# Kernel optimization log

Measured on AMD Instinct MI355X. Metric: run time of the kernel, lower is better.

## Reference

```python
import jax, jax.numpy as jnp
from jax import lax

D_MODEL = 2048
BATCH = 1
SEQ = 8192
DEPTH = 4

GRID_W = 64
CTX_LEN = 256
RMS_EPS = 1e-6
N_BRANCH = 3
BRANCH_WIDTH = D_MODEL // 2

A_HEAD_DIM = 64
A_HEADS = BRANCH_WIDTH // A_HEAD_DIM
A_WIDTH = A_HEADS * A_HEAD_DIM
LORA_W = 96
LORA_A = 96
LORA_G = 256
GN_EPS = 64e-5
RWKV_COLS = 3 * A_WIDTH + 2 * LORA_W + 2 * LORA_A + LORA_G

QK_NOPE = 128
QK_ROPE = 64
V_DIM = 128
B_HEADS = BRANCH_WIDTH // V_DIM
Q_LORA = 448
KV_LORA = 128
MLA_COLS = Q_LORA + KV_LORA + QK_ROPE
MLA_SCALE = (QK_NOPE + QK_ROPE) ** -0.5
ROPE_BASE = 10000.0

C_HEAD_DIM = 64
C_HEADS = BRANCH_WIDTH // C_HEAD_DIM
C_WIDTH = C_HEADS * C_HEAD_DIM
WIN_ROWS = 8
WIN_COLS = 16
NA_COLS = 3 * C_WIDTH
NA_SCALE = C_HEAD_DIM ** -0.5

GATE_COLS = N_BRANCH * D_MODEL
IN_COLS = RWKV_COLS + MLA_COLS + NA_COLS + GATE_COLS
D_FF = 4 * D_MODEL
Q_BLOCK = 128


def split_cols(u, sizes):
    out, start = [], 0
    for s in sizes:
        out.append(u[..., start:start + s])
        start += s
    return out


def rms_norm(x, g):
    xf = x.astype(jnp.float32)
    y = xf * lax.rsqrt(jnp.mean(xf * xf, axis=-1, keepdims=True) + RMS_EPS)
    return (y * g.astype(jnp.float32)).astype(x.dtype)


def modulate(h, shift, scale):
    return h * (1.0 + scale) + shift


def sq_relu_mlp(h, w1, w2):
    return jnp.square(jax.nn.relu(h @ w1)) @ w2


def axial_angles(seq):
    t = jnp.arange(seq)
    row = (t // GRID_W).astype(jnp.float32)
    col = (t % GRID_W).astype(jnp.float32)
    n_freq = QK_ROPE // 4
    inv = ROPE_BASE ** (-jnp.arange(n_freq, dtype=jnp.float32) / n_freq)
    return row[:, None] * inv[None, :], col[:, None] * inv[None, :]


def rotate_half(x, ang):
    n = x.shape[-1] // 2
    cos, sin = jnp.cos(ang).astype(x.dtype), jnp.sin(ang).astype(x.dtype)
    x1, x2 = x[..., :n], x[..., n:]
    return jnp.concatenate([x1 * cos - x2 * sin, x1 * sin + x2 * cos], axis=-1)


def rope_2d(x, ang_row, ang_col):
    h = QK_ROPE // 2
    return jnp.concatenate([rotate_half(x[..., :h], ang_row), rotate_half(x[..., h:], ang_col)], axis=-1)


def blocked_attention(q, k, v, scale):
    B, Tq, H, dq = q.shape
    nb = Tq // Q_BLOCK
    qb = jnp.moveaxis(q.reshape(B, nb, Q_BLOCK, H, dq), 1, 0)

    def one_block(qi):
        s = jnp.einsum("bqhd,bkhd->bhqk", qi, k).astype(jnp.float32) * scale
        p = jax.nn.softmax(s, axis=-1).astype(v.dtype)
        return jnp.einsum("bhqk,bkhd->bqhd", p, v)

    o = lax.map(one_block, qb)
    return jnp.moveaxis(o, 0, 1).reshape(B, Tq, H * v.shape[-1])


def dw_conv3(u, w):
    up = jnp.pad(u, ((0, 0), (1, 1), (0, 0)))
    return w[0] * up[:, :-2] + w[1] * up[:, 1:-1] + w[2] * up[:, 2:]


def heads_a(t):
    return t.reshape(*t.shape[:-1], A_HEADS, A_HEAD_DIM)


def rwkv_prepare(u, lp):
    B, T, _ = u.shape
    f32 = jnp.float32
    u = dw_conv3(u, lp["rwkv_conv"])
    r, k, v, wd, ad, gd = split_cols(u, (A_WIDTH, A_WIDTH, A_WIDTH, 2 * LORA_W, 2 * LORA_A, LORA_G))
    wd = wd.reshape(B, T, 2, LORA_W)
    ad = ad.reshape(B, T, 2, LORA_A)
    z = (lp["rwkv_w0"] + jnp.einsum("btzl,zlc->btzc", jnp.tanh(wd), lp["rwkv_w_up"])).astype(f32)
    decay = jnp.exp(-jnp.exp(-jax.nn.softplus(-z) - 0.5))
    a = jax.nn.sigmoid((lp["rwkv_a0"] + jnp.einsum("btzl,zlc->btzc", ad, lp["rwkv_a_up"])).astype(f32))
    kf = k.astype(f32)
    kk = heads_a(kf * lp["rwkv_k_k"].astype(f32))
    kk = kk / jnp.maximum(jnp.sqrt(jnp.sum(kk * kk, axis=-1, keepdims=True)), 1e-12)
    k_dir = kf[:, :, None, :] * (1.0 + (a - 1.0) * lp["rwkv_k_a"].astype(f32))
    return {"r": heads_a(r.astype(f32)), "k": heads_a(k_dir), "v": heads_a(v.astype(f32)),
            "kk": kk, "w": heads_a(decay), "a": heads_a(a), "gd": gd}


def rwkv7_scan(s0, p, d, reverse, with_outputs):
    w, k, a = p["w"][:, :, d], p["k"][:, :, d], p["a"][:, :, d]
    kk, v = p["kk"], p["v"]
    xs = (w, k, v, kk, kk * a) + ((p["r"],) if with_outputs else ())
    xs = tuple(jnp.moveaxis(t, 1, 0) for t in xs)

    def step(S, inp):
        w_t, k_t, v_t, kk_t, b_t = inp[:5]
        sa = jnp.einsum("bhvk,bhk->bhv", S, kk_t)
        S = S * w_t[:, :, None, :] - sa[..., None] * b_t[:, :, None, :] + v_t[..., None] * k_t[:, :, None, :]
        y = jnp.einsum("bhvk,bhk->bhv", S, inp[5]) if with_outputs else None
        return S, y

    s_fin, ys = lax.scan(step, s0, xs, reverse=reverse)
    return s_fin, (jnp.moveaxis(ys, 0, 1) if with_outputs else None)


def rwkv_readout(y, p, lp):
    B, T = y.shape[:2]
    mu = jnp.mean(y, axis=-1, keepdims=True)
    var = jnp.mean(jnp.square(y - mu), axis=-1, keepdims=True)
    yn = ((y - mu) * lax.rsqrt(var + GN_EPS)).reshape(B, T, A_WIDTH) * lp["rwkv_ln_g"] + lp["rwkv_ln_b"]
    k_mean = 0.5 * (p["k"][:, :, 0] + p["k"][:, :, 1])
    bonus = (jnp.sum(p["r"] * k_mean * lp["rwkv_r_k"], axis=-1, keepdims=True) * p["v"]).reshape(B, T, A_WIDTH)
    g = jax.nn.sigmoid(p["gd"]) @ lp["rwkv_g_up"]
    return (yn + bonus) * g


def rwkv_mixer(u, u_c, lp, need_ctx_out):
    p, pc = rwkv_prepare(u, lp), rwkv_prepare(u_c, lp)
    s0 = jnp.zeros((u.shape[0], A_HEADS, A_HEAD_DIM, A_HEAD_DIM), jnp.float32)
    ys, ys_c = [], []
    for d, reverse in enumerate((False, True)):
        s_ctx, y_c = rwkv7_scan(s0, pc, d, reverse, need_ctx_out)
        _, y_l = rwkv7_scan(s_ctx, p, d, reverse, True)
        ys.append(y_l)
        ys_c.append(y_c)
    out = rwkv_readout(ys[0] + ys[1], p, lp).astype(u.dtype)
    out_c = rwkv_readout(ys_c[0] + ys_c[1], pc, lp).astype(u.dtype) if need_ctx_out else None
    return out, out_c


def mla_queries(u, lp, ang_row, ang_col, rotate):
    B, T, _ = u.shape
    q = (rms_norm(u[..., :Q_LORA], lp["mla_q_norm_g"]) @ lp["mla_w_uq"]).reshape(B, T, B_HEADS, QK_NOPE + QK_ROPE)
    if rotate:
        q = jnp.concatenate([q[..., :QK_NOPE], rope_2d(q[..., QK_NOPE:], ang_row[:, None], ang_col[:, None])], axis=-1)
    return q


def mla_keys(u, lp, ang_row, ang_col, rotate):
    B, T, _ = u.shape
    _, kvd, kr = split_cols(u, (Q_LORA, KV_LORA, QK_ROPE))
    kv = (rms_norm(kvd, lp["mla_kv_norm_g"]) @ lp["mla_w_ukv"]).reshape(B, T, B_HEADS, QK_NOPE + V_DIM)
    k_pe = rope_2d(kr, ang_row, ang_col) if rotate else kr
    k = jnp.concatenate([kv[..., :QK_NOPE], jnp.broadcast_to(k_pe[:, :, None, :], (B, T, B_HEADS, QK_ROPE))], axis=-1)
    return k, kv[..., QK_NOPE:]


def mla_mixer(u, u_c, lp, ang_row, ang_col, need_ctx_out):
    k_c, v_c = mla_keys(u_c, lp, None, None, False)
    k_l, v_l = mla_keys(u, lp, ang_row, ang_col, True)
    q_l = mla_queries(u, lp, ang_row, ang_col, True)
    k_all = jnp.concatenate([k_c, k_l], axis=1)
    v_all = jnp.concatenate([v_c, v_l], axis=1)
    out = blocked_attention(q_l, k_all, v_all, MLA_SCALE)
    out_c = blocked_attention(mla_queries(u_c, lp, None, None, False), k_c, v_c, MLA_SCALE) if need_ctx_out else None
    return out, out_c


def na_mixer(u, u_c, rpb, need_ctx_out):
    B, T, _ = u.shape
    L = u_c.shape[1]
    rows = T // GRID_W
    wr = min(WIN_ROWS, rows)
    q, k, v = [t.reshape(B, rows, GRID_W, C_HEADS, C_HEAD_DIM) for t in split_cols(u, (C_WIDTH,) * 3)]
    qc, kc, vc = [t.reshape(B, L, C_HEADS, C_HEAD_DIM) for t in split_cols(u_c, (C_WIDTH,) * 3)]
    cols = jnp.arange(GRID_W)
    col_idx = jnp.clip(cols - WIN_COLS // 2, 0, GRID_W - WIN_COLS)[:, None] + jnp.arange(WIN_COLS)
    rpb_cols = rpb[:, :, col_idx - cols[:, None] + WIN_COLS - 1]
    n_win = wr * WIN_COLS

    def one_row(i):
        r0 = jnp.clip(i - wr // 2, 0, rows - wr)
        q_i = lax.dynamic_index_in_dim(q, i, axis=1, keepdims=False)
        k_win = lax.dynamic_slice_in_dim(k, r0, wr, axis=1)[:, :, col_idx]
        v_win = lax.dynamic_slice_in_dim(v, r0, wr, axis=1)[:, :, col_idx]
        bias = jnp.take(rpb_cols, r0 + jnp.arange(wr) - i + WIN_ROWS - 1, axis=1)
        s_win = (jnp.einsum("bqhd,brqchd->bhqrc", q_i, k_win).astype(jnp.float32) * NA_SCALE
                 + jnp.transpose(bias, (0, 2, 1, 3))[None].astype(jnp.float32))
        s_ctx = jnp.einsum("bqhd,bkhd->bhqk", q_i, kc).astype(jnp.float32) * NA_SCALE
        s = jnp.concatenate([s_win.reshape(B, C_HEADS, GRID_W, n_win), s_ctx], axis=-1)
        p = jax.nn.softmax(s, axis=-1).astype(v.dtype)
        p_win = p[..., :n_win].reshape(B, C_HEADS, GRID_W, wr, WIN_COLS)
        return (jnp.einsum("bhqrc,brqchd->bqhd", p_win, v_win)
                + jnp.einsum("bhqk,bkhd->bqhd", p[..., n_win:], vc))

    o = lax.map(one_row, jnp.arange(rows))
    out = jnp.moveaxis(o, 0, 1).reshape(B, T, C_WIDTH)
    out_c = blocked_attention(qc, kc, vc, NA_SCALE) if need_ctx_out else None
    return out, out_c


def merge_branches(ys, ug, w_branch, w_out):
    gates = jax.nn.sigmoid(ug.astype(jnp.float32)).astype(ug.dtype)
    merged = gates[..., :D_MODEL] * (ys[0] @ w_branch[0])
    for i in range(1, N_BRANCH):
        merged = merged + gates[..., i * D_MODEL:(i + 1) * D_MODEL] * (ys[i] @ w_branch[i])
    return merged @ w_out


def token_mixers(h, hc, lp, ang_row, ang_col, need_ctx_out):
    sizes = (RWKV_COLS, MLA_COLS, NA_COLS, GATE_COLS)
    ua, ub, uc, ug = split_cols(h @ lp["w_in"], sizes)
    ua_c, ub_c, uc_c, ug_c = split_cols(hc @ lp["w_in"], sizes)
    ya, ya_c = rwkv_mixer(ua, ua_c, lp, need_ctx_out)
    yb, yb_c = mla_mixer(ub, ub_c, lp, ang_row, ang_col, need_ctx_out)
    yc, yc_c = na_mixer(uc, uc_c, lp["na_rpb"], need_ctx_out)
    out = merge_branches((ya, yb, yc), ug, lp["w_branch"], lp["w_out"])
# ... rest of the reference not shown
```

## Files before the change

kernel.hip:

```cpp
#include <hip/hip_runtime.h>
#include <cstdio>
#include <cstdint>

#define LAS __attribute__((address_space(3)))
typedef unsigned short bf16_t;
typedef short bf16x8 __attribute__((ext_vector_type(8)));
typedef short bf16x4 __attribute__((ext_vector_type(4)));
typedef float f32x4 __attribute__((ext_vector_type(4)));
typedef float f32x2 __attribute__((ext_vector_type(2)));
typedef unsigned u32x4 __attribute__((ext_vector_type(4)));
typedef unsigned u32x2 __attribute__((ext_vector_type(2)));

constexpr int D = 2048, SEQ = 8192, CTXL = 256, MROWS = SEQ + CTXL, DEPTH = 4, GRIDW = 64;
constexpr int IN_COLS = 13568, RWKV_COLS = 3712, MLA_OFF = 3712, NA_OFF = 4352, GATE_OFF = 7424, DFF = 8192;
constexpr int AW = 1024;
constexpr int QLORA = 448, KVLORA = 128, QKROPE = 64, QKNOPE = 128, VDIM = 128, BHEADS = 8, QHD = 192;
constexpr float RMS_EPS = 1e-6f, GN_EPS = 64e-5f;
constexpr float LOG2E = 1.4426950408889634f;

constexpr size_t al256(size_t x) { return (x + 255) & ~(size_t)255; }
constexpr size_t WS_CTL = 0;
constexpr size_t CTL_BYTES = 65536;
constexpr size_t WS_MOD = WS_CTL + CTL_BYTES;
constexpr size_t WS_LBIAS = al256(WS_MOD + (size_t)DEPTH * 2 * 6 * D * 4);
// ... 612 lines not shown
    __syncthreads();
    for (int i = F.tid; i < 3 * RWKV_COLS / 4; i += NTHREADS) *(LAS f32x4*)(cw + 4 * i) = *(const f32x4*)(conv + 4 * i);
    __syncthreads();
    for (int row = F.bid * 8 + F.wave; row < MROWS; row += F.nb * 8) {
        const bool lat = row < SEQ; const int rr = lat ? row : row - SEQ, slen = lat ? SEQ : CTXL;
        const bool hp = rr > 0, hn = rr < slen - 1;
        const bf16_t* uc = U + (size_t)row * IN_COLS;
        u32x4 wc_[8], wp_[8], wn_[8];
#pragma unroll
        for (int it = 0; it < 8; ++it) {
            const int gi = it * 64 + F.lane, col = (gi < RWKV_COLS / 8 ? gi : 0) * 8;
            wc_[it] = *(const u32x4*)(uc + col);
            wp_[it] = hp ? *(const u32x4*)(uc - IN_COLS + col) : zero4;
            wn_[it] = hn ? *(const u32x4*)(uc + IN_COLS + col) : zero4;
        }
        asm volatile("" ::: "memory");
#pragma unroll
        for (int it = 0; it < 8; ++it) {
            const int gi = it * 64 + F.lane;
            if (gi < RWKV_COLS / 8) {
                const int col = gi * 8;
                float c[8], p[8], n[8], o[8]; unpack8(wc_[it], c); unpack8(wp_[it], p); unpack8(wn_[it], n);
                const f32x4 k0a = *(const LAS f32x4*)(cw + col), k0b = *(const LAS f32x4*)(cw + col + 4);
                const f32x4 k1a = *(const LAS f32x4*)(cw + RWKV_COLS + col), k1b = *(const LAS f32x4*)(cw + RWKV_COLS + col + 4);
                const f32x4 k2a = *(const LAS f32x4*)(cw + 2 * RWKV_COLS + col), k2b = *(const LAS f32x4*)(cw + 2 * RWKV_COLS + col + 4);
#pragma unroll
                for (int j = 0; j < 4; ++j) { o[j] = k0a[j] * p[j] + k1a[j] * c[j] + k2a[j] * n[j]; o[4 + j] = k0b[j] * p[4 + j] + k1b[j] * c[4 + j] + k2b[j] * n[4 + j]; }
                if (it < 6) {
                    float* dst = (it < 2 ? Rf : (it < 4 ? Kf : Vf)) + (size_t)row * AW + (it & 1) * 512 + F.lane * 8;
                    *(f32x4*)dst = (f32x4){o[0], o[1], o[2], o[3]}; *(f32x4*)(dst + 4) = (f32x4){o[4], o[5], o[6], o[7]};
                } else if (col < 3264) {
                    const int d = (col - 3072) >= 96 ? 1 : 0, cc = (col - 3072) - 96 * d;
#pragma unroll
                    for (int j = 0; j < 8; ++j) o[j] = tanhf(o[j]);
                    *(u32x4*)(LA + ((size_t)d * MROWS + row) * 256 + cc) = pack8(o);
                } else if (col < 3456) {
                    const int d = (col - 3264) >= 96 ? 1 : 0, cc = (col - 3264) - 96 * d;
                    *(u32x4*)(LA + ((size_t)(2 + d) * MROWS + row) * 256 + cc) = pack8(o);
                } else {
#pragma unroll
                    for (int j = 0; j < 8; ++j) o[j] = sigmoidf_(o[j]);
                    *(u32x4*)(LA + ((size_t)4 * MROWS + row) * 256 + (col - 3456)) = pack8(o);
                }
            }
        }
        {
            float x[8]; float ss = 0.f;
            if (F.lane < 56) { unpack8(*(const u32x4*)(uc + MLA_OFF + F.lane * 8), x);
#pragma unroll
                for (int j = 0; j < 8; ++j) ss += x[j] * x[j]; }
            ss = wave_sum(ss, F.lane);
            const float rstd = rsqrtf(ss * (1.0f / QLORA) + RMS_EPS);
            if (F.lane < 56) {
#pragma unroll
                for (int j = 0; j < 8; ++j) x[j] = x[j] * rstd * qg[F.lane * 8 + j];
                *(u32x4*)(QL + (size_t)row * 512 + F.lane * 8) = pack8(x);
            }
            float y[8]; float s2 = 0.f;
            if (F.lane < 16) { unpack8(*(const u32x4*)(uc + MLA_OFF + QLORA + F.lane * 8), y);
#pragma unroll
                for (int j = 0; j < 8; ++j) s2 += y[j] * y[j]; }
            s2 = wave_sum(s2, F.lane);
            const float rstd2 = rsqrtf(s2 * (1.0f / KVLORA) + RMS_EPS);
            if (F.lane < 16) {
#pragma unroll
                for (int j = 0; j < 8; ++j) y[j] = y[j] * rstd2 * kvg[F.lane * 8 + j];
                *(u32x4*)(KVL + (size_t)row * 256 + F.lane * 8) = pack8(y);
            }
        }
        {
            const float xv = bf2f(uc[MLA_OFF + QLORA + KVLORA + F.lane]);
            const float pv = shx(xv, 16, F.lane);
            float o = xv;
            if (lat) {
                const int ai = (F.lane < 32 ? 0 : 16) + (F.lane & 15);
                const float cs = rope[((size_t)row * 32 + ai) * 2], sn = rope[((size_t)row * 32 + ai) * 2 + 1];
                o = ((F.lane & 16) == 0) ? (xv * cs - pv * sn) : (pv * sn + xv * cs);
            }
            const bf16_t ob = f2bf(o);
#pragma unroll
            for (int hh = 0; hh < 8; ++hh) KC[(size_t)row * 1536 + hh * 192 + 128 + F.lane] = ob;
        }
    }
}

constexpr int SC_TC = 32;
constexpr int SC_STEP_FLOATS = 6 * 64;
constexpr int SC_BUF_BYTES = SC_TC * SC_STEP_FLOATS * 4;
constexpr int SC_CS_OFF = 2 * SC_BUF_BYTES;
constexpr int SC_Y_OFF = SC_CS_OFF + 2 * SC_TC * 2 * 4;

__device__ __forceinline__ float dpp_allsum16(float x) {
    x += __int_as_float(__builtin_amdgcn_update_dpp(0, __float_as_int(x), 0xB1, 0xF, 0xF, true));
    x += __int_as_float(__builtin_amdgcn_update_dpp(0, __float_as_int(x), 0x4E, 0xF, 0xF, true));
    x += __int_as_float(__builtin_amdgcn_update_dpp(0, __float_as_int(x), 0x141, 0xF, 0xF, true));
    x += __int_as_float(__builtin_amdgcn_update_dpp(0, __float_as_int(x), 0x140, 0xF, 0xF, true));
    return x;
}

__device__ __forceinline__ int scan_row(int dir, int s) {
    if (dir == 0) return s < CTXL ? SEQ + s : s - CTXL;
    return s < CTXL ? SEQ + (CTXL - 1) - s : (SEQ - 1) - (s - CTXL);
}

__device__ __forceinline__ void readout_phase(const Frame& F, int l) {
    unsigned char* ws = F.ws;
    const float* Rf = (const float*)(ws + WS_RF); const float* Kf = (const float*)(ws + WS_KF); const float* Vf = (const float*)(ws + WS_VF);
    const float* A0 = (const float*)(ws + WS_AD); const float* A1 = A0 + (size_t)MROWS * AW;
    const float* Y0 = (const float*)(ws + WS_Y); const float* Y1 = Y0 + (size_t)MROWS * AW;
    const float* G = (const float*)(ws + WS_G);
    bf16_t* YC = (bf16_t*)(ws + WS_YCAT);
    const float* lng = F.in[I_LNG] + (size_t)l * AW; const float* lnb = F.in[I_LNB] + (size_t)l * AW;
    const float* ka = F.in[I_KA] + (size_t)l * AW; const float* rk = F.in[I_RK] + (size_t)l * AW;
    for (int it = F.bid * 8 + F.wave; it < MROWS * 16; it += F.nb * 8) {
        const int row = it >> 4, head = it & 15, c = head * 64 + F.lane;
        const size_t o = (size_t)row * AW + c;
        const float y = Y0[o] + Y1[o];
        const float mu = wave_sum(y, F.lane) * (1.0f / 64.0f);
        const float dv = y - mu;
        const float var = wave_sum(dv * dv, F.lane) * (1.0f / 64.0f);
        const float yn = dv * rsqrtf(var + GN_EPS) * lng[c] + lnb[c];
        const float k = Kf[o], kac = ka[c];
        const float kmean = 0.5f * (k * (1.0f + (sigmoidf_(A0[o]) - 1.0f) * kac) + k * (1.0f + (sigmoidf_(A1[o]) - 1.0f) * kac));
        const float bsum = wave_sum(Rf[o] * kmean * rk[c], F.lane);
        const float outv = (yn + bsum * Vf[o]) * G[o];
        YC[(size_t)row * 3072 + c] = f2bf(outv);
    }
}

constexpr float NEG_BIG = -1.0e30f;
__device__ __forceinline__ float fexp2(float x) { return __builtin_amdgcn_exp2f(x); }
__device__ __forceinline__ bf16x8 tr_pair(const LAS unsigned char* p0, const LAS unsigned char* p1) {
    const bf16x4 a = __builtin_amdgcn_ds_read_tr16_b64_v4i16((LAS bf16x4*)p0), b = __builtin_amdgcn_ds_read_tr16_b64_v4i16((LAS bf16x4*)p1);
    return (bf16x8){a[0], a[1], a[2], a[3], b[0], b[1], b[2], b[3]};
}
template <int NKS> __device__ __forceinline__ void sm_update(f32x4 (&s)[NKS], float& m, float& l, float& alpha, int lane, float sc) {
    float mx = fmaxf(fmaxf(s[0][0], s[0][1]), fmaxf(s[0][2], s[0][3]));
#pragma unroll
    for (int k = 1; k < NKS; ++k) mx = fmaxf(fmaxf(mx, s[k][0]), fmaxf(fmaxf(s[k][1], s[k][2]), s[k][3]));
    mx = rows_max(mx);
    const float mn = fmaxf(m, mx * sc); alpha = fexp2(m - mn); m = mn;
    float sum = 0.f;
#pragma unroll
    for (int k = 0; k < NKS; ++k) {
#pragma unroll
        for (int j = 0; j < 4; ++j) { const float p = fexp2(__builtin_fmaf(s[k][j], sc, -mn)); s[k][j] = p; sum += p; } }
    l = l * alpha + sum;
}
__device__ __forceinline__ bf16x8 pack_p(const f32x4 a, const f32x4 b) {
    u32x4 w; w.x = cvt_pk_bf16(a[0], a[1]); w.y = cvt_pk_bf16(a[2], a[3]); w.z = cvt_pk_bf16(b[0], b[1]); w.w = cvt_pk_bf16(b[2], b[3]);
    return __builtin_bit_cast(bf16x8, w);
}

constexpr int MA_KSTR = 416, MA_VSTR = 288, MA_KBUF = 64 * MA_KSTR, MA_VBUF = 64 * MA_VSTR;
constexpr int MA_K_OFF = 0, MA_V_OFF = 3 * MA_KBUF;
static_assert(MA_V_OFF + 3 * MA_VBUF <= LDS_BAR_OFF - 64, "MLA LDS map");

__device__ __forceinline__ void mla_unit(const Frame& F, int h, int q0, int key0, int ntiles) {
    unsigned char* ws = F.ws;
    const bf16_t* Q = (const bf16_t*)(ws + WS_Q); const bf16_t* KC = (const bf16_t*)(ws + WS_KC); const bf16_t* VC = (const bf16_t*)(ws + WS_VC);
    const float* rope = (const float*)(ws + WS_ROPE);
    bf16_t* YC = (bf16_t*)(ws + WS_YCAT);
    const int qi = F.lane & 15, g = F.lane >> 4;
    constexpr float SC = 0.07216878364870322f * LOG2E;
    bf16x8 Qf[2][6];
#pragma unroll
    for (int qs = 0; qs < 2; ++qs) {
        const int qr = q0 + F.wave * 32 + qs * 16 + qi;
        const bf16_t* qp = Q + (size_t)qr * 1536 + h * QHD;
#pragma unroll
        for (int kk = 0; kk < 4; ++kk) Qf[qs][kk] = *(const bf16x8*)(qp + 32 * kk + 8 * g);
#pragma unroll
        for (int kk = 4; kk < 6; ++kk) {
            const int d0 = 32 * kk + 8 * g;
            const u32x4 own = *(const u32x4*)(qp + d0);
            if (qr < SEQ) {
                const u32x4 par = *(const u32x4*)(qp + d0 + ((g < 2) ? 16 : -16));
                float xo[8], xp[8], o[8]; unpack8(own, xo); unpack8(par, xp);
                const float* rp = rope + ((size_t)qr * 32 + (kk - 4) * 16 + 8 * (g & 1)) * 2;
#pragma unroll
                for (int j = 0; j < 8; ++j) { const float cs = rp[2 * j], sn = rp[2 * j + 1]; o[j] = (g < 2) ? (xo[j] * cs - xp[j] * sn) : (xp[j] * sn + xo[j] * cs); }
                Qf[qs][kk] = __builtin_bit_cast(bf16x8, pack8(o));
            } else Qf[qs][kk] = __builtin_bit_cast(bf16x8, own);
        }
    }
    f32x4 O[2][8];
#pragma unroll
    for (int qs = 0; qs < 2; ++qs)
#pragma unroll
        for (int dt = 0; dt < 8; ++dt) O[qs][dt] = zero4v();
    float m[2] = {NEG_BIG, NEG_BIG}, l[2] = {0.f, 0.f};
    unsigned ko[4], vo[3];
#pragma unroll
    for (int i = 0; i < 4; ++i) { const int sl = ((i < 3) ? (F.wave + 8 * i) : (24 + (F.wave & 1))) * 64 + F.lane, key = sl / 26, part = sl - key * 26;
        ko[i] = (unsigned)((key0 + key) * 1536 + h * 192 + ((part < 24) ? part : 0) * 8) * 2u; }
#pragma unroll
    for (int i = 0; i < 3; ++i) { const int sl = ((i < 2) ? (F.wave + 8 * i) : (16 + (F.wave & 1))) * 64 + F.lane, key = sl / 18, part = sl - key * 18;
        vo[i] = (unsigned)((key0 + key) * 1024 + h * 128 + ((part < 16) ? part : 0) * 8) * 2u; }
    const __amdgpu_buffer_rsrc_t rK = __builtin_amdgcn_make_buffer_rsrc((void*)KC, 0, 0x7ffffff0, 0x00020000), rV = __builtin_amdgcn_make_buffer_rsrc((void*)VC, 0, 0x7ffffff0, 0x00020000);
#define MLA_DMA(t_, slot_) do { const int ks_ = (t_) * (64 * 1536 * 2), vs_ = (t_) * (64 * 1024 * 2);        \
        LAS unsigned char* kb_ = F.lds + MA_K_OFF + (slot_) * MA_KBUF; LAS unsigned char* vb_ = F.lds + MA_V_OFF + (slot_) * MA_VBUF; \
        _Pragma("unroll") for (int i = 0; i < 3; ++i) __builtin_amdgcn_raw_ptr_buffer_load_lds(rK, (LAS void*)(kb_ + (F.wave + 8 * i) * 1024), 16, ko[i], ks_, 0, 0); \
        if (F.wave >= 6) __builtin_amdgcn_raw_ptr_buffer_load_lds(rK, (LAS void*)(kb_ + (24 + (F.wave & 1)) * 1024), 16, ko[3], ks_, 0, 0); \
        _Pragma("unroll") for (int i = 0; i < 2; ++i) __builtin_amdgcn_raw_ptr_buffer_load_lds(rV, (LAS void*)(vb_ + (F.wave + 8 * i) * 1024), 16, vo[i], vs_, 0, 0); \
        if (F.wave == 4 || F.wave == 5) __builtin_amdgcn_raw_ptr_buffer_load_lds(rV, (LAS void*)(vb_ + (16 + (F.wave & 1)) * 1024), 16, vo[2], vs_, 0, 0); } while (0)
    __syncthreads();
    MLA_DMA(0, 0); MLA_DMA(1, 1);
    asm volatile("s_waitcnt vmcnt(0)" ::: "memory");
    lds_barrier();
    const int krd = qi * MA_KSTR + 16 * g;
    const int vrd = (4 * g + (qi >> 2)) * MA_VSTR + (qi & 3) * 8;
    f32x4 s[2][4];
#define MLA_H1(slot_) do { const LAS unsigned char* kb = F.lds + MA_K_OFF + (slot_) * MA_KBUF; \
        _Pragma("unroll") for (int ks = 0; ks < 4; ++ks) { s[0][ks] = zero4v(); s[1][ks] = zero4v(); \
            _Pragma("unroll") for (int kk = 0; kk < 6; ++kk) { const bf16x8 kf = *(const LAS bf16x8*)(kb + krd + ks * 16 * MA_KSTR + kk * 64); \
                s[0][ks] = __builtin_amdgcn_mfma_f32_16x16x32_bf16(kf, Qf[0][kk], s[0][ks], 0, 0, 0); \
                s[1][ks] = __builtin_amdgcn_mfma_f32_16x16x32_bf16(kf, Qf[1][kk], s[1][ks], 0, 0, 0); } } } while (0)
#define MLA_H2(slot_) do { const LAS unsigned char* vb = F.lds + MA_V_OFF + (slot_) * MA_VBUF; \
        bf16x8 P[2][2]; \
        _Pragma("unroll") for (int qs = 0; qs < 2; ++qs) { \
            float alpha; sm_update<4>(s[qs], m[qs], l[qs], alpha, F.lane, SC); \
            if (__builtin_amdgcn_ballot_w64(alpha != 1.0f) != 0ull) {        \
                _Pragma("unroll") for (int dt = 0; dt < 8; ++dt) O[qs][dt] = O[qs][dt] * alpha; } \
            P[qs][0] = pack_p(s[qs][0], s[qs][1]); P[qs][1] = pack_p(s[qs][2], s[qs][3]); } \
        _Pragma("unroll") for (int kst = 0; kst < 2; ++kst) { \
            _Pragma("unroll") for (int dt = 0; dt < 8; ++dt) { const LAS unsigned char* vp = vb + vrd + kst * 32 * MA_VSTR + dt * 32; \
                const bf16x8 vf = tr_pair(vp, vp + 16 * MA_VSTR); \
                O[0][dt] = __builtin_amdgcn_mfma_f32_16x16x32_bf16(vf, P[0][kst], O[0][dt], 0, 0, 0); \
                O[1][dt] = __builtin_amdgcn_mfma_f32_16x16x32_bf16(vf, P[1][kst], O[1][dt], 0, 0, 0); } } } while (0)
    int sc = 0, sn2 = 2;
    for (int t = 0; t < ntiles; ++t) {
        if (t + 2 < ntiles) MLA_DMA(t + 2, sn2);
        MLA_H1(sc);
        MLA_H2(sc);
        if (t + 2 < ntiles) { if (F.wave < 4) asm volatile("s_waitcnt vmcnt(5)" ::: "memory"); else asm volatile("s_waitcnt vmcnt(6)" ::: "memory"); }
        else asm volatile("s_waitcnt vmcnt(0)" ::: "memory");
        lds_barrier();
        sc = (sc == 2) ? 0 : sc + 1; sn2 = (sn2 == 2) ? 0 : sn2 + 1;
    }
#undef MLA_H1
#undef MLA_H2
#undef MLA_DMA
#pragma unroll
    for (int qs = 0; qs < 2; ++qs) {
        const float lt = rows_sum(l[qs]);
        const float inv = 1.0f / lt;
        const int qr = q0 + F.wave * 32 + qs * 16 + qi;
        bf16_t* op = YC + (size_t)qr * 3072 + 1024 + h * VDIM + 4 * g;
#pragma unroll
        for (int dt = 0; dt < 8; ++dt) { const f32x4 o = O[qs][dt] * inv; u32x2 w; w.x = cvt_pk_bf16(o[0], o[1]); w.y = cvt_pk_bf16(o[2], o[3]); *(u32x2*)(op + dt * 16) = w; }
    }
}

constexpr int NA_KSTR = 288, NA_VSTR = 288, NA_KBUF = 64 * NA_KSTR, NA_VBUF = 64 * NA_VSTR;
constexpr int NA_K_OFF = 0, NA_V_OFF = 3 * NA_KBUF, NA_RPB_OFF = NA_V_OFF + 3 * NA_VBUF;
static_assert(NA_RPB_OFF + 4096 <= LDS_BAR_OFF - 64, "NA LDS map");

__device__ __forceinline__ void na_unit(const Frame& F, int l, int gi, int hp) {
    unsigned char* ws = F.ws;
    const bf16_t* U = (const bf16_t*)(ws + WS_U);
    bf16_t* YC = (bf16_t*)(ws + WS_YCAT);
    const int qi = F.lane & 15, g = F.lane >> 4, g4 = F.wave & 3, hh = F.wave >> 2, h = hp * 2 + hh;
    const bool lat = gi < 128;
    const int r0 = lat ? min(max(gi - 4, 0), 120) : 0;
    const int np = lat ? 12 : 4;
    const int qr = (lat ? gi * 64 : SEQ + (gi - 128) * 64) + 16 * g4 + qi;
    constexpr float SC = 0.125f * LOG2E;
    bf16x8 Qf[2];
#pragma unroll
    for (int kk = 0; kk < 2; ++kk) Qf[kk] = *(const bf16x8*)(U + (size_t)qr * IN_COLS + NA_OFF + h * 64 + 32 * kk + 8 * g);
    f32x4 O[4];
#pragma unroll
    for (int dt = 0; dt < 4; ++dt) O[dt] = zero4v();
    float m = NEG_BIG, lsum = 0.f;
    unsigned ko[3], vo[3];
#pragma unroll
    for (int i = 0; i < 3; ++i) { const int sl = ((i < 2) ? (F.wave + 8 * i) : (16 + (F.wave & 1))) * 64 + F.lane, key = sl / 18, part = sl - key * 18;
        const unsigned e = (unsigned)(key * IN_COLS + NA_OFF + hp * 128 + ((part < 16) ? part : 0) * 8);
        ko[i] = (e + 1024u) * 2u; vo[i] = (e + 2048u) * 2u; }
    const __amdgpu_buffer_rsrc_t rU = __builtin_amdgcn_make_buffer_rsrc((void*)U, 0, 0x7ffffff0, 0x00020000);
#define NA_PIECE_ROW(p) ((lat && (p) < 8) ? (r0 + (p)) * 64 : SEQ + ((p) - (lat ? 8 : 0)) * 64)
#define NA_DMA(p_, slot_) do { const int so_ = NA_PIECE_ROW(p_) * (IN_COLS * 2); \
        LAS unsigned char* kb_ = F.lds + NA_K_OFF + (slot_) * NA_KBUF; LAS unsigned char* vb_ = F.lds + NA_V_OFF + (slot_) * NA_VBUF; \
        _Pragma("unroll") for (int i = 0; i < 2; ++i) { __builtin_amdgcn_raw_ptr_buffer_load_lds(rU, (LAS void*)(kb_ + (F.wave + 8 * i) * 1024), 16, ko[i], so_, 0, 0); \
            __builtin_amdgcn_raw_ptr_buffer_load_lds(rU, (LAS void*)(vb_ + (F.wave + 8 * i) * 1024), 16, vo[i], so_, 0, 0); } \
        if (F.wave < 2) { __builtin_amdgcn_raw_ptr_buffer_load_lds(rU, (LAS void*)(kb_ + (16 + F.wave) * 1024), 16, ko[2], so_, 0, 0); \
            __builtin_amdgcn_raw_ptr_buffer_load_lds(rU, (LAS void*)(vb_ + (16 + F.wave) * 1024), 16, vo[2], so_, 0, 0); } } while (0)
    __syncthreads();
    if (lat) { LAS float* rp = (LAS float*)(F.lds + NA_RPB_OFF); const float* src = F.in[I_RPB] + ((size_t)l * 16 + hp * 2) * 465;
        for (int i = F.tid; i < 930; i += NTHREADS) rp[i] = src[i] * LOG2E; }
    NA_DMA(0, 0); NA_DMA(1, 1);
    asm volatile("s_waitcnt vmcnt(0)" ::: "memory");
    lds_barrier();
    const int c0 = (g4 == 0) ? 0 : (g4 == 1 ? 8 : (g4 == 2 ? 24 : 32));
    const int qc = 16 * g4 + qi, cs_ = min(max(qc - 8, 0), 48);
    const int krd = qi * NA_KSTR + hh * 128 + 16 * g;
    const int vrd = (4 * g + (qi >> 2)) * NA_VSTR + hh * 128 + (qi & 3) * 8;
    const LAS float* rpb = (const LAS float*)(F.lds + NA_RPB_OFF) + hh * 465;
    int sc = 0, sn2 = 2;
    for (int p = 0; p < np; ++p) {
        if (p + 2 < np) NA_DMA(p + 2, sn2);
        const LAS unsigned char* kb = F.lds + NA_K_OFF + sc * NA_KBUF;
        const LAS unsigned char* vb = F.lds + NA_V_OFF + sc * NA_VBUF;
        const bool win = lat && p < 8;
        const int ntl = win ? 1 : 2;
        for (int tl = 0; tl < ntl; ++tl) {
            const int kbase = win ? c0 : tl * 32;
            f32x4 s[2];
#pragma unroll
            for (int ks = 0; ks < 2; ++ks) {
                s[ks] = zero4v();
#pragma unroll
                for (int kk = 0; kk < 2; ++kk) {
                    const bf16x8 kf = *(const LAS bf16x8*)(kb + krd + (kbase + ks * 16) * NA_KSTR + kk * 64);
                    s[ks] = __builtin_amdgcn_mfma_f32_16x16x32_bf16(kf, Qf[kk], s[ks], 0, 0, 0);
                }
            }
            if (win) {
                const int dr = (r0 + p) - gi + 7;
#pragma unroll
                for (int ks = 0; ks < 2; ++ks)
#pragma unroll
                    for (int j = 0; j < 4; ++j) {
                        const int cc = c0 + 16 * ks + 4 * g + j, rel = cc - cs_;
                        const bool valid = (rel >= 0) && (rel < 16);
                        const int bi = min(max(cc - qc + 15, 0), 30);
                        const float bias = rpb[dr * 31 + bi];
                        s[ks][j] = valid ? (s[ks][j] * SC + bias) : NEG_BIG;
                    }
            } else {
#pragma unroll
                for (int ks = 0; ks < 2; ++ks) s[ks] = s[ks] * SC;
            }
            float alpha; sm_update<2>(s, m, lsum, alpha, F.lane, 1.0f);
#pragma unroll
            for (int dt = 0; dt < 4; ++dt) O[dt] = O[dt] * alpha;
            const bf16x8 P = pack_p(s[0], s[1]);
#pragma unroll
            for (int dt = 0; dt < 4; ++dt) {
                const LAS unsigned char* vp = vb + vrd + kbase * NA_VSTR + dt * 32;
                const bf16x8 vf = tr_pair(vp, vp + 16 * NA_VSTR);
                O[dt] = __builtin_amdgcn_mfma_f32_16x16x32_bf16(vf, P, O[dt], 0, 0, 0);
            }
        }
        if (p + 2 < np) { if (F.wave < 2) asm volatile("s_waitcnt vmcnt(6)" ::: "memory"); else asm volatile("s_waitcnt vmcnt(4)" ::: "memory"); }
        else asm volatile("s_waitcnt vmcnt(0)" ::: "memory");
        lds_barrier();
        sc = (sc == 2) ? 0 : sc + 1; sn2 = (sn2 == 2) ? 0 : sn2 + 1;
    }
#undef NA_DMA
#undef NA_PIECE_ROW
    const float lt = rows_sum(lsum);
    const float inv = 1.0f / lt;
    bf16_t* op = YC + (size_t)qr * 3072 + 2048 + h * 64 + 4 * g;
#pragma unroll
    for (int dt = 0; dt < 4; ++dt) { const f32x4 o = O[dt] * inv; u32x2 w; w.x = cvt_pk_bf16(o[0], o[1]); w.y = cvt_pk_bf16(o[2], o[3]); *(u32x2*)(op + dt * 16) = w; }
}

__device__ __forceinline__ void attn_phase(const Frame& F, int l, int flags) {
    if (!(flags & 2)) {
        for (int u = F.bid; u < 256; u += F.nb) mla_unit(F, u & 7, (u >> 3) * 256, 0, MROWS / 64);
        for (int v = F.nb - 1 - F.bid; v < 8; v += F.nb) mla_unit(F, v, SEQ, SEQ, CTXL / 64);
    }
    if (!(flags & 4)) {
        unsigned* q = (unsigned*)(F.ws + WS_CTL) + 8192 + l * 64;
        volatile LAS unsigned* slot = (volatile LAS unsigned*)(F.lds + LDS_BAR_OFF - 64);
        for (;;) {
            __syncthreads();
            if (F.tid == 0) *slot = __hip_atomic_fetch_add(q, 1u, __ATOMIC_RELAXED, __HIP_MEMORY_SCOPE_AGENT);
            __syncthreads();
            const int u = (int)*slot;
            if (u >= 1056) break;
            na_unit(F, l, u >> 3, u & 7);
        }
    }
}

constexpr int CH_NCH = MROWS / 64;
constexpr int CH_NTASK = 32 * CH_NCH;
constexpr int CS = 144;
constexpr int CF = 68;
constexpr int CIMG = 64 * CS;
constexpr int O_KT = 0, O_RT = CIMG, O_BH = 2 * CIMG, O_KH = 3 * CIMG, O_V = 4 * CIMG, O_BB = 5 * CIMG  , O_KB = 6 * CIMG  ,
              O_AAK = 7 * CIMG  , O_ARB = 8 * CIMG, O_ARK = 9 * CIMG, O_T = 10 * CIMG, O_AF = 11 * CIMG, O_TF = O_AF + 64 * CF * 4, O_TOT = O_TF + 64 * CF * 4,
              O_GL = O_TOT + 8 * 64 * 4, O_CHEND = O_GL + 256;
static_assert(O_CHEND <= LDS_BAR_OFF, "chunk LDS map");

__device__ __forceinline__ bf16x8 ch_rowread(const LAS unsigned char* img, int tile, int ks, int qi, int g) {
    return *(const LAS bf16x8*)(img + (16 * tile + qi) * CS + (32 * ks + 8 * g) * 2);
}
__device__ __forceinline__ bf16x8 ch_trread(const LAS unsigned char* img, int tile, int ks, int qi, int g) {
    const LAS unsigned char* p = img + (32 * ks + 8 * g + (qi >> 2)) * CS + (16 * tile + 4 * (qi & 3)) * 2;
    return tr_pair(p, p + 4 * CS);
}
__device__ __forceinline__ void ch_store_bf16(LAS unsigned char* img, int tr, int tc, int qi, int g, const f32x4 v) {
#pragma unroll
    for (int jj = 0; jj < 4; ++jj) *(LAS bf16_t*)(img + (16 * tr + 4 * g + jj) * CS + (16 * tc + qi) * 2) = f2bf(v[jj]);
}
#define MFMA_BF(a, b, c) __builtin_amdgcn_mfma_f32_16x16x32_bf16(a, b, c, 0, 0, 0)
#define MFMA_F32(a, b, c) __builtin_amdgcn_mfma_f32_16x16x4f32(a, b, c, 0, 0, 0)

__device__ __forceinline__ void rwkvA_phase(const Frame& F, int l) {
    unsigned char* ws = F.ws;
// ... 502 lines not shown
```

Before: 9.485 ms.

## Switch MLA attention inner loop to 32x32x16 MFMA tiles

Rewrites the MLA flash-attention unit so each wave computes QK^T and PV with 32x32x16 bf16 MFMA instructions instead of pairs of 16x16x32 ones. Each lane now owns one query row, which changes the Q fragment layout, the softmax reduction (a permlane32 swap instead of row shuffles) and the output write pattern. The K LDS row stride shrinks and the K DMA slot mapping is redone to match the new read layout. The aim is fewer MFMA issues and fewer LDS fragment reads per tile, at the cost of different LDS bank-conflict behaviour and more accumulator registers per lane.

Result: no change. 9.366 ms (-1.3%).

```diff
diff --git a/kernel.hip b/kernel.hip
--- a/kernel.hip
+++ b/kernel.hip
@@ -788,103 +788,124 @@
     return __builtin_bit_cast(bf16x8, w);
 }
 
-constexpr int MA_KSTR = 416, MA_VSTR = 288, MA_KBUF = 64 * MA_KSTR, MA_VBUF = 64 * MA_VSTR;
+typedef float f32x16 __attribute__((ext_vector_type(16)));
+constexpr int MA_KSTR = 400, MA_VSTR = 288, MA_KBUF = 64 * MA_KSTR, MA_VBUF = 64 * MA_VSTR;
 constexpr int MA_K_OFF = 0, MA_V_OFF = 3 * MA_KBUF;
 static_assert(MA_V_OFF + 3 * MA_VBUF <= LDS_BAR_OFF - 64, "MLA LDS map");
+#define MFMA32(a, b, c) __builtin_amdgcn_mfma_f32_32x32x16_bf16(a, b, c, 0, 0, 0)
 
 __device__ __forceinline__ void mla_unit(const Frame& F, int h, int q0, int key0, int ntiles) {
     unsigned char* ws = F.ws;
     const bf16_t* Q = (const bf16_t*)(ws + WS_Q); const bf16_t* KC = (const bf16_t*)(ws + WS_KC); const bf16_t* VC = (const bf16_t*)(ws + WS_VC);
     const float* rope = (const float*)(ws + WS_ROPE);
     bf16_t* YC = (bf16_t*)(ws + WS_YCAT);
-    const int qi = F.lane & 15, g = F.lane >> 4;
+    const int ql = F.lane & 31, hh = F.lane >> 5, qr = q0 + F.wave * 32 + ql;
     constexpr float SC = 0.07216878364870322f * LOG2E;
-    bf16x8 Qf[2][6];
-#pragma unroll
-    for (int qs = 0; qs < 2; ++qs) {
-        const int qr = q0 + F.wave * 32 + qs * 16 + qi;
+    bf16x8 Qf[12];
+    {
         const bf16_t* qp = Q + (size_t)qr * 1536 + h * QHD;
 #pragma unroll
-        for (int kk = 0; kk < 4; ++kk) Qf[qs][kk] = *(const bf16x8*)(qp + 32 * kk + 8 * g);
-#pragma unroll
-        for (int kk = 4; kk < 6; ++kk) {
-            const int d0 = 32 * kk + 8 * g;
+        for (int ks = 0; ks < 8; ++ks) Qf[ks] = *(const bf16x8*)(qp + 16 * ks + 8 * hh);
+#pragma unroll
+        for (int ks = 8; ks < 12; ++ks) {
+            const int d0 = 16 * ks + 8 * hh;
             const u32x4 own = *(const u32x4*)(qp + d0);
             if (qr < SEQ) {
-                const u32x4 par = *(const u32x4*)(qp + d0 + ((g < 2) ? 16 : -16));
+                const u32x4 par = *(const u32x4*)(qp + d0 + ((ks & 1) ? -16 : 16));
                 float xo[8], xp[8], o[8]; unpack8(own, xo); unpack8(par, xp);
-                const float* rp = rope + ((size_t)qr * 32 + (kk - 4) * 16 + 8 * (g & 1)) * 2;
-#pragma unroll
-                for (int j = 0; j < 8; ++j) { const float cs = rp[2 * j], sn = rp[2 * j + 1]; o[j] = (g < 2) ? (xo[j] * cs - xp[j] * sn) : (xp[j] * sn + xo[j] * cs); }
-                Qf[qs][kk] = __builtin_bit_cast(bf16x8, pack8(o));
-            } else Qf[qs][kk] = __builtin_bit_cast(bf16x8, own);
-        }
-    }
-    f32x4 O[2][8];
-#pragma unroll
-    for (int qs = 0; qs < 2; ++qs)
-#pragma unroll
-        for (int dt = 0; dt < 8; ++dt) O[qs][dt] = zero4v();
-    float m[2] = {NEG_BIG, NEG_BIG}, l[2] = {0.f, 0.f};
+                const float* rp = rope + ((size_t)qr * 32 + ((ks - 8) >> 1) * 16 + 8 * hh) * 2;
+#pragma unroll
+                for (int j = 0; j < 8; ++j) { const float cs = rp[2 * j], sn = rp[2 * j + 1]; o[j] = (ks & 1) ? (xp[j] * sn + xo[j] * cs) : (xo[j] * cs - xp[j] * sn); }
+                Qf[ks] = __builtin_bit_cast(bf16x8, pack8(o));
+            } else Qf[ks] = __builtin_bit_cast(bf16x8, own);
+        }
+    }
+    f32x16 O[4];
+#pragma unroll
+    for (int dt = 0; dt < 4; ++dt) { const f32x4 z = zero4v();
+#pragma unroll
+        for (int r = 0; r < 16; ++r) O[dt][r] = z[r & 3]; }
+    float m = NEG_BIG, l = 0.f;
     unsigned ko[4], vo[3];
 #pragma unroll
-    for (int i = 0; i < 4; ++i) { const int sl = ((i < 3) ? (F.wave + 8 * i) : (24 + (F.wave & 1))) * 64 + F.lane, key = sl / 26, part = sl - key * 26;
+    for (int i = 0; i < 4; ++i) { const int sl = ((i < 3) ? (F.wave + 8 * i) : 24) * 64 + F.lane, key = sl / 25, part = sl - key * 25;
         ko[i] = (unsigned)((key0 + key) * 1536 + h * 192 + ((part < 24) ? part : 0) * 8) * 2u; }
 #pragma unroll
     for (int i = 0; i < 3; ++i) { const int sl = ((i < 2) ? (F.wave + 8 * i) : (16 + (F.wave & 1))) * 64 + F.lane, key = sl / 18, part = sl - key * 18;
         vo[i] = (unsigned)((key0 + key) * 1024 + h * 128 + ((part < 16) ? part : 0) * 8) * 2u; }
     const __amdgpu_buffer_rsrc_t rK = __builtin_amdgcn_make_buffer_rsrc((void*)KC, 0, 0x7ffffff0, 0x00020000), rV = __builtin_amdgcn_make_buffer_rsrc((void*)VC, 0, 0x7ffffff0, 0x00020000);
-#define MLA_DMA(t_, slot_) do { const int ks_ = (t_) * (64 * 1536 * 2), vs_ = (t_) * (64 * 1024 * 2);        \
+#define MLA_DMA(t_, slot_) do { const int ks_ = (t_) * (64 * 1536 * 2), vs_ = (t_) * (64 * 1024 * 2); \
         LAS unsigned char* kb_ = F.lds + MA_K_OFF + (slot_) * MA_KBUF; LAS unsigned char* vb_ = F.lds + MA_V_OFF + (slot_) * MA_VBUF; \
         _Pragma("unroll") for (int i = 0; i < 3; ++i) __builtin_amdgcn_raw_ptr_buffer_load_lds(rK, (LAS void*)(kb_ + (F.wave + 8 * i) * 1024), 16, ko[i], ks_, 0, 0); \
-        if (F.wave >= 6) __builtin_amdgcn_raw_ptr_buffer_load_lds(rK, (LAS void*)(kb_ + (24 + (F.wave & 1)) * 1024), 16, ko[3], ks_, 0, 0); \
+        if (F.wave == 6) __builtin_amdgcn_raw_ptr_buffer_load_lds(rK, (LAS void*)(kb_ + 24 * 1024), 16, ko[3], ks_, 0, 0); \
         _Pragma("unroll") for (int i = 0; i < 2; ++i) __builtin_amdgcn_raw_ptr_buffer_load_lds(rV, (LAS void*)(vb_ + (F.wave + 8 * i) * 1024), 16, vo[i], vs_, 0, 0); \
         if (F.wave == 4 || F.wave == 5) __builtin_amdgcn_raw_ptr_buffer_load_lds(rV, (LAS void*)(vb_ + (16 + (F.wave & 1)) * 1024), 16, vo[2], vs_, 0, 0); } while (0)
     __syncthreads();
     MLA_DMA(0, 0); MLA_DMA(1, 1);
     asm volatile("s_waitcnt vmcnt(0)" ::: "memory");
     lds_barrier();
-    const int krd = qi * MA_KSTR + 16 * g;
-    const int vrd = (4 * g + (qi >> 2)) * MA_VSTR + (qi & 3) * 8;
-    f32x4 s[2][4];
-#define MLA_H1(slot_) do { const LAS unsigned char* kb = F.lds + MA_K_OFF + (slot_) * MA_KBUF; \
-        _Pragma("unroll") for (int ks = 0; ks < 4; ++ks) { s[0][ks] = zero4v(); s[1][ks] = zero4v(); \
-            _Pragma("unroll") for (int kk = 0; kk < 6; ++kk) { const bf16x8 kf = *(const LAS bf16x8*)(kb + krd + ks * 16 * MA_KSTR + kk * 64); \
-                s[0][ks] = __builtin_amdgcn_mfma_f32_16x16x32_bf16(kf, Qf[0][kk], s[0][ks], 0, 0, 0); \
-                s[1][ks] = __builtin_amdgcn_mfma_f32_16x16x32_bf16(kf, Qf[1][kk], s[1][ks], 0, 0, 0); } } } while (0)
-#define MLA_H2(slot_) do { const LAS unsigned char* vb = F.lds + MA_V_OFF + (slot_) * MA_VBUF; \
-        bf16x8 P[2][2]; \
-        _Pragma("unroll") for (int qs = 0; qs < 2; ++qs) { \
-            float alpha; sm_update<4>(s[qs], m[qs], l[qs], alpha, F.lane, SC); \
-            if (__builtin_amdgcn_ballot_w64(alpha != 1.0f) != 0ull) {        \
-                _Pragma("unroll") for (int dt = 0; dt < 8; ++dt) O[qs][dt] = O[qs][dt] * alpha; } \
-            P[qs][0] = pack_p(s[qs][0], s[qs][1]); P[qs][1] = pack_p(s[qs][2], s[qs][3]); } \
-        _Pragma("unroll") for (int kst = 0; kst < 2; ++kst) { \
-            _Pragma("unroll") for (int dt = 0; dt < 8; ++dt) { const LAS unsigned char* vp = vb + vrd + kst * 32 * MA_VSTR + dt * 32; \
-                const bf16x8 vf = tr_pair(vp, vp + 16 * MA_VSTR); \
-                O[0][dt] = __builtin_amdgcn_mfma_f32_16x16x32_bf16(vf, P[0][kst], O[0][dt], 0, 0, 0); \
-                O[1][dt] = __builtin_amdgcn_mfma_f32_16x16x32_bf16(vf, P[1][kst], O[1][dt], 0, 0, 0); } } } while (0)
+    const int krd = ql * MA_KSTR + 16 * hh;
+    const int vrd = (4 * hh + ((F.lane & 15) >> 2)) * MA_VSTR + (((F.lane >> 4) & 1) * 16 + (F.lane & 3) * 4) * 2;
     int sc = 0, sn2 = 2;
     for (int t = 0; t < ntiles; ++t) {
         if (t + 2 < ntiles) MLA_DMA(t + 2, sn2);
-        MLA_H1(sc);
-        MLA_H2(sc);
-        if (t + 2 < ntiles) { if (F.wave < 4) asm volatile("s_waitcnt vmcnt(5)" ::: "memory"); else asm volatile("s_waitcnt vmcnt(6)" ::: "memory"); }
+        const LAS unsigned char* kb = F.lds + MA_K_OFF + sc * MA_KBUF;
+        const LAS unsigned char* vb = F.lds + MA_V_OFF + sc * MA_VBUF;
+        f32x16 s[2];
+#pragma unroll
+        for (int kt = 0; kt < 2; ++kt) {
+            { const f32x4 z = zero4v();
+#pragma unroll
+              for (int r = 0; r < 16; ++r) s[kt][r] = z[r & 3]; }
+#pragma unroll
+            for (int ks = 0; ks < 12; ++ks) { const bf16x8 kf = *(const LAS bf16x8*)(kb + krd + kt * 32 * MA_KSTR + ks * 32); s[kt] = MFMA32(kf, Qf[ks], s[kt]); }
+        }
+        float mx = fmaxf(fmaxf(s[0][0], s[0][1]), s[0][2]);
+#pragma unroll
+        for (int kt = 0; kt < 2; ++kt)
+#pragma unroll
+            for (int r = 0; r < 16; ++r) mx = fmaxf(mx, s[kt][r]);
+        { const auto q2 = __builtin_amdgcn_permlane32_swap(__float_as_uint(mx), __float_as_uint(mx), false, false); mx = fmaxf(__uint_as_float(q2[0]), __uint_as_float(q2[1])); }
+        const float mn = fmaxf(m, mx * SC), alpha = fexp2(m - mn); m = mn;
+        float sum = 0.f;
+#pragma unroll
+        for (int kt = 0; kt < 2; ++kt)
+#pragma unroll
+            for (int r = 0; r < 16; ++r) { const float p = fexp2(__builtin_fmaf(s[kt][r], SC, -mn)); s[kt][r] = p; sum += p; }
+        l = l * alpha + sum;
+        if (__builtin_amdgcn_ballot_w64(alpha != 1.0f) != 0ull) {
+#pragma unroll
+            for (int dt = 0; dt < 4; ++dt) O[dt] = O[dt] * alpha; }
+        bf16x8 Pf[2][2];
+#pragma unroll
+        for (int kt = 0; kt < 2; ++kt)
+#pragma unroll
+            for (int s2 = 0; s2 < 2; ++s2) { u32x4 w; w.x = cvt_pk_bf16(s[kt][8 * s2], s[kt][8 * s2 + 1]); w.y = cvt_pk_bf16(s[kt][8 * s2 + 2], s[kt][8 * s2 + 3]);
+                w.z = cvt_pk_bf16(s[kt][8 * s2 + 4], s[kt][8 * s2 + 5]); w.w = cvt_pk_bf16(s[kt][8 * s2 + 6], s[kt][8 * s2 + 7]); Pf[kt][s2] = __builtin_bit_cast(bf16x8, w); }
+#pragma unroll
+        for (int kt = 0; kt < 2; ++kt)
+#pragma unroll
+            for (int s2 = 0; s2 < 2; ++s2)
+#pragma unroll
+                for (int dt = 0; dt < 4; ++dt) { const LAS unsigned char* vp = vb + vrd + (32 * kt + 16 * s2) * MA_VSTR + dt * 64;
+                    const bf16x8 vf = tr_pair(vp, vp + 8 * MA_VSTR);
+                    O[dt] = MFMA32(vf, Pf[kt][s2], O[dt]); }
+        if (t + 2 < ntiles) { if (F.wave >= 4 && F.wave <= 6) asm volatile("s_waitcnt vmcnt(6)" ::: "memory"); else asm volatile("s_waitcnt vmcnt(5)" ::: "memory"); }
         else asm volatile("s_waitcnt vmcnt(0)" ::: "memory");
         lds_barrier();
         sc = (sc == 2) ? 0 : sc + 1; sn2 = (sn2 == 2) ? 0 : sn2 + 1;
     }
-#undef MLA_H1
-#undef MLA_H2
 #undef MLA_DMA
-#pragma unroll
-    for (int qs = 0; qs < 2; ++qs) {
-        const float lt = rows_sum(l[qs]);
+    {
+        float lt = l;
+        { const auto q2 = __builtin_amdgcn_permlane32_swap(__float_as_uint(lt), __float_as_uint(lt), false, false); lt = __uint_as_float(q2[0]) + __uint_as_float(q2[1]); }
         const float inv = 1.0f / lt;
-        const int qr = q0 + F.wave * 32 + qs * 16 + qi;
-        bf16_t* op = YC + (size_t)qr * 3072 + 1024 + h * VDIM + 4 * g;
-#pragma unroll
-        for (int dt = 0; dt < 8; ++dt) { const f32x4 o = O[qs][dt] * inv; u32x2 w; w.x = cvt_pk_bf16(o[0], o[1]); w.y = cvt_pk_bf16(o[2], o[3]); *(u32x2*)(op + dt * 16) = w; }
+        bf16_t* op = YC + (size_t)qr * 3072 + 1024 + h * VDIM + 4 * hh;
+#pragma unroll
+        for (int dt = 0; dt < 4; ++dt)
+#pragma unroll
+            for (int rg = 0; rg < 4; ++rg) { u32x2 w; w.x = cvt_pk_bf16(O[dt][4 * rg] * inv, O[dt][4 * rg + 1] * inv); w.y = cvt_pk_bf16(O[dt][4 * rg + 2] * inv, O[dt][4 * rg + 3] * inv);
+                *(u32x2*)(op + 32 * dt + 8 * rg) = w; }
     }
 }
 
```
